# Kernel tuning notes

Hardware: AMD Instinct MI355X
Metric: run time of the kernel (lower is better)

The kernel has to match this reference:

```python
import jax
import jax.numpy as jnp
from jax import lax

D_MODEL = 2048
BATCH = 1
SEQ = 16384
DEPTH = 2

MLA_HEADS = D_MODEL // 256
MLA_NOPE_DIM = 128
MLA_ROPE_DIM = 64
MLA_V_DIM = 128
Q_LORA = D_MODEL // 4
KV_LORA = D_MODEL // 8
SWA_HEADS = D_MODEL // 256
SWA_KV_HEADS = SWA_HEADS // 4
SWA_HEAD_DIM = 128
WINDOW = 128
Q_BLOCK = 128
ROPE_THETA = 10000.0
MLA_OUT = MLA_HEADS * MLA_V_DIM
SWA_OUT = SWA_HEADS * SWA_HEAD_DIM
D_MIX = MLA_OUT + SWA_OUT
C_Q_END = Q_LORA
C_KV_END = C_Q_END + KV_LORA
K_PE_END = C_KV_END + MLA_ROPE_DIM
Q_S_END = K_PE_END + SWA_HEADS * SWA_HEAD_DIM
K_S_END = Q_S_END + SWA_KV_HEADS * SWA_HEAD_DIM
IN_COLS = K_S_END + SWA_KV_HEADS * SWA_HEAD_DIM
D_FF_DENSE = 5632
N_EXPERTS = 8
TOP_K = 2
D_FF_EXPERT = 7168
MOE_BLOCK = 512
N_DENSE = (DEPTH + 1) // 2
N_MOE = DEPTH // 2
ALPHA = (2 * DEPTH) ** 0.25
BETA = (8 * DEPTH) ** -0.25
LN_EPS = 1e-5
RMS_EPS = 1e-6
NEG_INF = -1e30


def layer_norm(x, g, b):
    xf = x.astype(jnp.float32)
    mu = jnp.mean(xf, axis=-1, keepdims=True)
    var = jnp.mean(jnp.square(xf - mu), axis=-1, keepdims=True)
    y = (xf - mu) * lax.rsqrt(var + LN_EPS) * g.astype(jnp.float32) + b.astype(jnp.float32)
    return y.astype(x.dtype)


def rms_norm(x, g):
    xf = x.astype(jnp.float32)
    y = xf * lax.rsqrt(jnp.mean(jnp.square(xf), axis=-1, keepdims=True) + RMS_EPS) * g.astype(jnp.float32)
    return y.astype(x.dtype)


def rope_tables(seq, dim):
    inv_freq = ROPE_THETA ** (-jnp.arange(0, dim, 2, dtype=jnp.float32) / dim)
    ang = jnp.arange(seq, dtype=jnp.float32)[:, None] * inv_freq[None, :]
    return jnp.cos(ang), jnp.sin(ang)


def apply_rope(t, cos, sin):
    tf = t.astype(jnp.float32)
    t1, t2 = jnp.split(tf, 2, axis=-1)
    c = cos[None, :, None, :]
    s = sin[None, :, None, :]
    return jnp.concatenate([t1 * c - t2 * s, t2 * c + t1 * s], axis=-1).astype(t.dtype)


def mla_attention(q_nope, q_pe, k_nope, k_pe, v):
    B, S, H, _ = q_nope.shape
    nb = S // Q_BLOCK
    scale = (MLA_NOPE_DIM + MLA_ROPE_DIM) ** -0.5
    qn = q_nope.reshape(B, nb, Q_BLOCK, H, MLA_NOPE_DIM).transpose(1, 0, 2, 3, 4)
    qp = q_pe.reshape(B, nb, Q_BLOCK, H, MLA_ROPE_DIM).transpose(1, 0, 2, 3, 4)

    def one_block(args):
        qn_b, qp_b = args
        s = (jnp.einsum('bqhd,bkhd->bhqk', qn_b, k_nope, preferred_element_type=jnp.float32)
             + jnp.einsum('bqhr,bkr->bhqk', qp_b, k_pe, preferred_element_type=jnp.float32)) * scale
        p = jax.nn.softmax(s, axis=-1).astype(v.dtype)
        return jnp.einsum('bhqk,bkhv->bqhv', p, v)

    o = lax.map(one_block, (qn, qp))
    return o.transpose(1, 0, 2, 3, 4).reshape(B, S, H, MLA_V_DIM)


def windowed_sink_gqa(q, k, v, sink):
    B, S, Hq, D = q.shape
    Hkv = k.shape[2]
    G = Hq // Hkv
    nb = S // Q_BLOCK
    qb = q.reshape(B, nb, Q_BLOCK, Hkv, G, D)
    pad = ((0, 0), (Q_BLOCK, Q_BLOCK), (0, 0), (0, 0))
    kp = jnp.pad(k, pad).reshape(B, nb + 2, Q_BLOCK, Hkv, D)
    vp = jnp.pad(v, pad).reshape(B, nb + 2, Q_BLOCK, Hkv, D)
    kb = jnp.concatenate([kp[:, :-2], kp[:, 1:-1], kp[:, 2:]], axis=2)
    vb = jnp.concatenate([vp[:, :-2], vp[:, 1:-1], vp[:, 2:]], axis=2)
    blk = jnp.arange(nb)[:, None] * Q_BLOCK
    qpos = blk + jnp.arange(Q_BLOCK)[None, :]
    kpos = blk - Q_BLOCK + jnp.arange(3 * Q_BLOCK)[None, :]
    mask = ((jnp.abs(qpos[:, :, None] - kpos[:, None, :]) <= WINDOW)
            & (kpos[:, None, :] >= 0) & (kpos[:, None, :] < S))
    s = jnp.einsum('bnqhgd,bnkhd->bnhgqk', qb, kb, preferred_element_type=jnp.float32) * (D ** -0.5)
    s = jnp.where(mask[None, :, None, None, :, :], s, NEG_INF)
    sink_f = sink.astype(jnp.float32).reshape(Hkv, G)[None, None, :, :, None, None]
    m = jnp.maximum(jnp.max(s, axis=-1, keepdims=True), sink_f)
    e = jnp.exp(s - m)
    p = (e / (jnp.sum(e, axis=-1, keepdims=True) + jnp.exp(sink_f - m))).astype(v.dtype)
    o = jnp.einsum('bnhgqk,bnkhd->bnqhgd', p, vb)
    return o.reshape(B, S, Hq, D)


def token_mixer(x, w_in, g_cq, w_qb, g_ckv, w_kvb, sink, g_out_mla, g_out_swa, w_out,
                cos_m, sin_m, cos_s, sin_s):
    B, S, _ = x.shape
    proj = x @ w_in
    c_q, c_kv, k_pe, q_s, k_s, v_s = jnp.split(
        proj, [C_Q_END, C_KV_END, K_PE_END, Q_S_END, K_S_END], axis=-1)
    q = (rms_norm(c_q, g_cq) @ w_qb).reshape(B, S, MLA_HEADS, MLA_NOPE_DIM + MLA_ROPE_DIM)
    q_nope = q[..., :MLA_NOPE_DIM]
    q_pe = apply_rope(q[..., MLA_NOPE_DIM:], cos_m, sin_m)
    kv = (rms_norm(c_kv, g_ckv) @ w_kvb).reshape(B, S, MLA_HEADS, MLA_NOPE_DIM + MLA_V_DIM)
    k_nope = kv[..., :MLA_NOPE_DIM]
    v_m = kv[..., MLA_NOPE_DIM:]
    k_pe = apply_rope(k_pe[:, :, None, :], cos_m, sin_m)[:, :, 0, :]
    o_mla = mla_attention(q_nope, q_pe, k_nope, k_pe, v_m).reshape(B, S, MLA_OUT)
    q_s = apply_rope(q_s.reshape(B, S, SWA_HEADS, SWA_HEAD_DIM), cos_s, sin_s)
    k_s = apply_rope(k_s.reshape(B, S, SWA_KV_HEADS, SWA_HEAD_DIM), cos_s, sin_s)
    v_s = v_s.reshape(B, S, SWA_KV_HEADS, SWA_HEAD_DIM)
    o_swa = windowed_sink_gqa(q_s, k_s, v_s, sink).reshape(B, S, SWA_OUT)
    merged = jnp.concatenate([rms_norm(o_mla, g_out_mla), rms_norm(o_swa, g_out_swa)], axis=-1)
    return merged @ w_out


def swiglu(x, wg, wu, wd):
    return (jax.nn.silu(x @ wg) * (x @ wu)) @ wd


def moe_swiglu(x, w_router, wg, wu, wd):
    B, S, D = x.shape
    N = B * S
    NK = N * TOP_K
    xf = x.reshape(N, D)
    logits = (xf @ w_router).astype(jnp.float32)
    top_l, top_e = lax.top_k(logits, TOP_K)
    gates = jax.nn.softmax(top_l, axis=-1).astype(x.dtype)
    flat_e = top_e.reshape(-1)
    flat_tok = jnp.repeat(jnp.arange(N, dtype=jnp.int32), TOP_K)
    flat_g = gates.reshape(-1)
    order = jnp.argsort(flat_e)
    se, stok, sg = flat_e[order], flat_tok[order], flat_g[order]
    counts = jnp.bincount(flat_e, length=N_EXPERTS)
    offs = jnp.cumsum(counts) - counts
    padded = (counts + MOE_BLOCK - 1) // MOE_BLOCK * MOE_BLOCK
    pad_end = jnp.cumsum(padded)
    pad_offs = pad_end - padded
    dest = pad_offs[se] + jnp.arange(NK, dtype=jnp.int32) - offs[se]
    cap = -(-NK // MOE_BLOCK) * MOE_BLOCK + N_EXPERTS * MOE_BLOCK
    n_blk = cap // MOE_BLOCK
    tok_buf = jnp.zeros((cap,), jnp.int32).at[dest].set(stok)
    gate_buf = jnp.zeros((cap,), x.dtype).at[dest].set(sg)
    blk_e = jnp.minimum(jnp.searchsorted(pad_end, jnp.arange(n_blk) * MOE_BLOCK, side='right'),
                        N_EXPERTS - 1).astype(jnp.int32)
    xs = xf[tok_buf].reshape(n_blk, MOE_BLOCK, D)

    def expert_block(args):
        xb, e = args
        return (jax.nn.silu(xb @ wg[e]) * (xb @ wu[e])) @ wd[e]

    ys = lax.map(expert_block, (xs, blk_e)).reshape(cap, D)
    out = jnp.zeros((N, D), x.dtype).at[tok_buf].add(ys * gate_buf[:, None])
    return out.reshape(B, S, D)


def setup_inputs(seed: int = 0) -> dict:
    key = jax.random.key(seed)
    ks = jax.random.split(key, 24)

    def nrm(k, shape, scale):
        return jax.random.normal(k, shape, jnp.float32) * scale

    def gain(k, shape):
        return 1.0 + 0.02 * jax.random.normal(k, shape, jnp.float32)

    x = jax.random.normal(ks[0], (BATCH, SEQ, D_MODEL), jnp.float32)
    v_cols = SWA_KV_HEADS * SWA_HEAD_DIM
    in_scale = jnp.concatenate([jnp.ones((IN_COLS - v_cols,), jnp.float32),
                                jnp.full((v_cols,), BETA, jnp.float32)])
    w_in = nrm(ks[1], (DEPTH, D_MODEL, IN_COLS), D_MODEL ** -0.5) * in_scale
    g_cq = gain(ks[2], (DEPTH, Q_LORA))
    w_qb = nrm(ks[3], (DEPTH, Q_LORA, MLA_HEADS * (MLA_NOPE_DIM + MLA_ROPE_DIM)), Q_LORA ** -0.5)
    g_ckv = gain(ks[4], (DEPTH, KV_LORA))
    kv_scale = jnp.tile(jnp.concatenate([jnp.ones((MLA_NOPE_DIM,), jnp.float32),
                                         jnp.full((MLA_V_DIM,), BETA, jnp.float32)]), MLA_HEADS)
    w_kvb = nrm(ks[5], (DEPTH, KV_LORA, MLA_HEADS * (MLA_NOPE_DIM + MLA_V_DIM)), KV_LORA ** -0.5) * kv_scale
    sink = nrm(ks[6], (DEPTH, SWA_HEADS), 0.5)
    g_out_mla = gain(ks[7], (DEPTH, MLA_OUT))
    g_out_swa = gain(ks[8], (DEPTH, SWA_OUT))
    w_out = nrm(ks[9], (DEPTH, D_MIX, D_MODEL), D_MIX ** -0.5 * BETA)
    ln1_g = gain(ks[10], (DEPTH, D_MODEL))
    ln1_b = nrm(ks[11], (DEPTH, D_MODEL), 0.02)
    dense_wg = nrm(ks[12], (N_DENSE, D_MODEL, D_FF_DENSE), D_MODEL ** -0.5 * BETA)
    dense_wu = nrm(ks[13], (N_DENSE, D_MODEL, D_FF_DENSE), D_MODEL ** -0.5 * BETA)
    dense_wd = nrm(ks[14], (N_DENSE, D_FF_DENSE, D_MODEL), D_FF_DENSE ** -0.5 * BETA)
    router_w = nrm(ks[15], (N_MOE, D_MODEL, N_EXPERTS), D_MODEL ** -0.5)
    moe_wg = nrm(ks[16], (N_MOE, N_EXPERTS, D_MODEL, D_FF_EXPERT), D_MODEL ** -0.5 * BETA)
    moe_wu = nrm(ks[17], (N_MOE, N_EXPERTS, D_MODEL, D_FF_EXPERT), D_MODEL ** -0.5 * BETA)
    moe_wd = nrm(ks[18], (N_MOE, N_EXPERTS, D_FF_EXPERT, D_MODEL), D_FF_EXPERT ** -0.5 * BETA)
    ln2_g = gain(ks[19], (DEPTH, D_MODEL))
    ln2_b = nrm(ks[20], (DEPTH, D_MODEL), 0.02)
# ... rest of the reference not shown
```

## Files before the change

### kernel.hip

```cpp
#include <hip/hip_runtime.h>
#include <cstdio>
#include <cstdint>

#define LAS __attribute__((address_space(3)))
#define GAS __attribute__((address_space(1)))
typedef unsigned short bf16_t;
typedef short bf16x8 __attribute__((ext_vector_type(8)));
typedef short s16x4 __attribute__((ext_vector_type(4)));
typedef float f32x4 __attribute__((ext_vector_type(4)));
typedef float f32x16 __attribute__((ext_vector_type(16)));
typedef unsigned u32x4 __attribute__((ext_vector_type(4)));
typedef unsigned u32x2 __attribute__((ext_vector_type(2)));

constexpr int S = 16384, D = 2048, DEPTH = 2;
constexpr int IN_COLS = 2368, IN_PAD = 2560, QCOLS = 1536, KVCOLS = 2048, QLORA = 512, KVLORA = 256;
constexpr int FF = 5632, FFE = 7168, NE = 8;
constexpr int MOE_ROWS = 34816;
constexpr float ALPHA = 1.41421356237309515f, LN_EPS = 1e-5f, RMS_EPS = 1e-6f;
constexpr float SCALE_MLA = 0.07216878364870322f, SCALE_SWA = 0.08838834764831845f;

__device__ __forceinline__ unsigned cvt_pk_bf16(float lo, float hi) { unsigned r; asm volatile("v_cvt_pk_bf16_f32 %0, %1, %2" : "=v"(r) : "v"(lo), "v"(hi)); return r; }

__device__ __forceinline__ unsigned pk_fp8x4(float a, float b, float c, float d) { int w = 0; w = __builtin_amdgcn_cvt_pk_fp8_f32(a, b, w, false); w = __builtin_amdgcn_cvt_pk_fp8_f32(c, d, w, true); return (unsigned)w; }
typedef int v6i32 __attribute__((ext_vector_type(6)));
// ... 19 lines not shown
constexpr size_t WS_COSM = 1 * MiB, WS_SINM = 3 * MiB, WS_COSS = 5 * MiB, WS_SINS = 9 * MiB;
constexpr size_t WS_PARTQ = 13 * MiB, WS_PARTKV = 14 * MiB, WS_PARTO = 15 * MiB;
constexpr size_t WS_SEL = 16 * MiB, WS_GATE = WS_SEL + 128 * 1024, WS_DEST = WS_GATE + 128 * 1024, WS_WGCNT = WS_DEST + 128 * 1024, WS_MOEMETA = WS_WGCNT + 32 * 1024, WS_ST1 = WS_MOEMETA + 4096, WS_ST2 = WS_ST1 + 128 * 1024;
constexpr size_t WS_W = 17 * MiB;
constexpr size_t SZ_WIN = (size_t)IN_PAD * D * 2, SZ_WQ = (size_t)QCOLS * QLORA * 2, SZ_WKV = (size_t)KVCOLS * KVLORA * 2, SZ_WOUT = (size_t)D * D * 2;
constexpr size_t WS_WIN = WS_W, WS_WQ = WS_WIN + 2 * SZ_WIN, WS_WKV = WS_WQ + 2 * SZ_WQ, WS_WOUT = WS_WKV + 2 * SZ_WKV;
constexpr size_t WS_WGU = WS_WOUT + 2 * SZ_WOUT, WS_WD = WS_WGU + (size_t)2 * FF * D, WS_WMGU = WS_WD + (size_t)D * FF;
constexpr size_t WS_WMD = WS_WMGU + (size_t)NE * 2 * FFE * D, WS_XA = WS_WMD + (size_t)NE * D * FFE;
constexpr size_t WS_XB = WS_XA + (size_t)S * D * 4, WS_X8 = WS_XB + (size_t)S * D * 2, WS_SCR = WS_X8 + (size_t)S * D;
constexpr size_t WS_CQ = WS_SCR, WS_CKV = WS_CQ + (size_t)S * 512 * 2, WS_KPE = WS_CKV + (size_t)S * 256 * 2, WS_QS = WS_KPE + (size_t)S * 64 * 2;
constexpr size_t WS_KS = WS_QS + (size_t)S * 1024 * 2, WS_VS = WS_KS + (size_t)S * 256 * 2, WS_Q = WS_VS + (size_t)S * 256 * 2, WS_KV = WS_Q + (size_t)S * QCOLS * 2;
constexpr size_t WS_OBUF = WS_KV + (size_t)S * KVCOLS * 2, WS_ATT_END = WS_OBUF + (size_t)S * D * 2;
constexpr size_t WS_XS = WS_SCR, WS_H = WS_XS + (size_t)MOE_ROWS * D * 2, WS_END0 = WS_H + (size_t)MOE_ROWS * FFE, WS_END = WS_END0 > WS_ATT_END ? WS_END0 : WS_ATT_END;
constexpr size_t WS_YP = (WS_END + 255) / 256 * 256, WS_END2 = WS_YP + (size_t)7 * 128 * 65536 * 2;
constexpr size_t WS_VT = (WS_END2 + 255) / 256 * 256, WS_END3 = WS_VT + (size_t)8 * 128 * S;
constexpr size_t WS_KN8 = (WS_END3 + 255) / 256 * 256, WS_END4 = WS_KN8 + (size_t)S * 512;
constexpr size_t WS_TAILMAP = WS_CTL + 512 * 1024;
static_assert(WS_H + (size_t)S * FF <= WS_END, "scratch union");
static_assert(WS_WIN % 256 == 0 && WS_XA % 256 == 0 && WS_H % 256 == 0 && WS_Q % 256 == 0, "alignment");
constexpr int CW_TMO = 0, CW_BAR = 4096;

#define XB_TMO      128
#define XB_XCNT(j)  (256  + 64 * (j))
#define XB_XSUB(j)  (1280 + 64 * (j))
#define XB_XGEN(j)  (2304 + 64 * (j))
#define XB_TOP      3328
#define XB_TOPGEN   3392
#define XCD_BAR_WORDS 3456
#define XB_SPIN_CAP (1u << 18)
__device__ __forceinline__ unsigned xb_ld(unsigned* p)              { return __hip_atomic_load(p, __ATOMIC_RELAXED, __HIP_MEMORY_SCOPE_AGENT); }
__device__ __forceinline__ unsigned xb_add(unsigned* p, unsigned v) { return __hip_atomic_fetch_add(p, v, __ATOMIC_RELAXED, __HIP_MEMORY_SCOPE_AGENT); }
// ... 298 lines not shown
        const int row0 = u.pm * BM + wr * 64 + fr;
        float rs[2][4];
#pragma unroll
        for (int ai = 0; ai < 2; ++ai)
#pragma unroll
            for (int m = 0; m < 4; ++m) { const f32x4* p = (const f32x4*)(partq + (size_t)(row0 + ai * HALF + m * 16) * 16); const f32x4 s = (p[0] + p[1]) + (p[2] + p[3]);
                rs[ai][m] = 1.0f / sqrtf(((s[0] + s[1]) + (s[2] + s[3])) * (1.0f / 512.0f) + RMS_EPS); }
#pragma unroll
        for (int bj = 0; bj < 2; ++bj) {
            const int tc0 = u.aux * BM + bj * HALF + wc * 32 + fq * 8, head = tc0 / 192, j = tc0 - head * 192;
            if (j < 128) {
#pragma unroll
                for (int ai = 0; ai < 2; ++ai)
#pragma unroll
                    for (int m = 0; m < 4; ++m) { const int row = row0 + ai * HALF + m * 16; const f32x4 qa = acc[ai][bj][m][0] * rs[ai][m], qb = acc[ai][bj][m][1] * rs[ai][m];
                        if (j < 64) { u32x2 w; w.x = pk_fp8x4(qa[0], qa[1], qa[2], qa[3]); w.y = pk_fp8x4(qb[0], qb[1], qb[2], qb[3]);
                            *(u32x2*)((unsigned char*)(q + (size_t)row * QCOLS + head * 192 + 128) + 64 + j) = w; }
                        else *(u32x4*)(q + (size_t)row * QCOLS + tc0) = pack8(rmant(qa), rmant(qb)); }
            } else {
                const int g = (j - 128) >> 3, col = head * 192 + 128 + 4 * g;
#pragma unroll
                for (int ai = 0; ai < 2; ++ai)
#pragma unroll
                    for (int m = 0; m < 4; ++m) { const int row = row0 + ai * HALF + m * 16; const f32x4 x1 = acc[ai][bj][m][0] * rs[ai][m], x2 = acc[ai][bj][m][1] * rs[ai][m];
                        const f32x4 c = *(const f32x4*)(cosm + (size_t)row * 32 + 4 * g), s = *(const f32x4*)(sinm + (size_t)row * 32 + 4 * g);
                        const f32x4 r1 = x1 * c - x2 * s, r2 = x2 * c + x1 * s; unsigned char* q8 = (unsigned char*)(q + (size_t)row * QCOLS + head * 192 + 128) + 4 * g;
                        *(unsigned*)q8 = pk_fp8x4(r1[0], r1[1], r1[2], r1[3]); *(unsigned*)(q8 + 32) = pk_fp8x4(r2[0], r2[1], r2[2], r2[3]); }
            }
        }
    }
};
struct EpiKV {
    static constexpr int MID_T = -1;
    static constexpr bool PERM = true;
    bf16_t* kv; const float* partkv; unsigned char* vt; unsigned char* kn8;
    __device__ __forceinline__ void operator()(const f32x4 (&acc)[2][2][4][2], const Unit& u, int wr, int wc, int fr, int fq) const {
        const int row0 = u.pm * BM + wr * 64 + fr;
#pragma unroll
        for (int ai = 0; ai < 2; ++ai)
#pragma unroll
            for (int m = 0; m < 4; ++m) { const int row = row0 + ai * HALF + m * 16; const f32x4* p = (const f32x4*)(partkv + (size_t)row * 8); const f32x4 s = p[0] + p[1];
                const float rs = 1.0f / sqrtf(((s[0] + s[1]) + (s[2] + s[3])) * (1.0f / 256.0f) + RMS_EPS);
                { const f32x4 ka = acc[ai][0][m][0] * rs, kb_ = acc[ai][0][m][1] * rs; const int c = wc * 32 + fq * 8;
                  if (wc < 2) { u32x2 w; w.x = pk_fp8x4(ka[0], ka[1], ka[2], ka[3]); w.y = pk_fp8x4(kb_[0], kb_[1], kb_[2], kb_[3]); *(u32x2*)(kn8 + (size_t)row * 512 + u.aux * 64 + c) = w; }
                  else *(u32x4*)(kv + (size_t)row * KVCOLS + u.aux * BM + c) = pack8(rmant(ka), rmant(kb_)); }
                { const f32x4 v0 = acc[ai][1][m][0] * rs, v1 = acc[ai][1][m][1] * rs; const unsigned w0 = pk_fp8x4(v0[0], v0[1], v0[2], v0[3]), w1 = pk_fp8x4(v1[0], v1[1], v1[2], v1[3]);
                  unsigned char* o = vt + ((size_t)(u.aux * 128 + wc * 32 + fq * 8)) * S + row;
#pragma unroll
                  for (int i = 0; i < 4; ++i) { o[(size_t)i * S] = (unsigned char)(w0 >> (8 * i)); o[(size_t)(4 + i) * S] = (unsigned char)(w1 >> (8 * i)); } } }
    }
};
struct EpiResid {
    static constexpr int MID_T = -1;
    static constexpr bool PERM = true;
    const float* xin; float* y; float sc;
    __device__ __forceinline__ void operator()(const f32x4 (&acc)[2][2][4][2], const Unit& u, int wr, int wc, int fr, int fq) const {
        const int row0 = u.pm * BM + wr * 64 + fr;
#pragma unroll
        for (int ai = 0; ai < 2; ++ai)
#pragma unroll
// ... 155 lines not shown
constexpr int OFF_V = 0, OFF_K = 3 * SHM_V, OFF_P = OFF_K + 2 * SHM_K,     OFF_WS = OFF_P + 2 * SHM_P, OFF_QP = OFF_WS + NW * 64 * 4, SHM_ATTN = OFF_QP + NW * 4096;
typedef LAS const char* lptr;
typedef short v4i16_t __attribute__((ext_vector_type(4)));
#define SBAR() __builtin_amdgcn_sched_barrier(0)
#define PIN(x) asm volatile("" : "+v"(x))
__device__ __forceinline__ int crow(int r, int hi) { return (r & 3) + 8 * (r >> 2) + 4 * hi; }
__device__ __forceinline__ bf16x8 ldk(lptr p) { return *(const LAS bf16x8*)p; }
__device__ __forceinline__ s16x4 vtr(lptr p) { return __builtin_bit_cast(s16x4, __builtin_amdgcn_ds_read_tr16_b64_v4i16((LAS v4i16_t*)p)); }
__device__ __forceinline__ int v_st(int k, int c) { const int kk = (k & ~0xC) | ((k & 4) << 1) | ((k & 8) >> 1); return ((kk >> 3) * 4 + (c >> 5)) * 512 + ((kk & 7) * 32 + (c & 31)) * 2; }
__device__ __forceinline__ int v_rd_base(int lane) { return ((lane & 3) << 3) | (((lane >> 2) & 3) << 6) | (((lane >> 4) & 1) << 5) | (((lane >> 5) & 1) << 8); }
__device__ __forceinline__ bf16x8 pk4(float a0, float a1, float a2, float a3, float a4, float a5, float a6, float a7) {
  const unsigned x0 = cvt_pk_bf16(a0, a1), x1 = cvt_pk_bf16(a2, a3), y0 = cvt_pk_bf16(a4, a5), y1 = cvt_pk_bf16(a6, a7);
  auto r0 = __builtin_amdgcn_permlane32_swap(x0, y0, false, false); auto r1 = __builtin_amdgcn_permlane32_swap(x1, y1, false, false);
  u32x4 w = {r0[0], r1[0], r0[1], r1[1]}; return __builtin_bit_cast(bf16x8, w);
}
constexpr int PD = 3;
constexpr int KP8 = 144;
template <bool R8> __device__ __forceinline__ bf16x8 kfrag(lptr kb, int n) { const int d0 = n >> 1, h = n & 1; return R8 ? ldk(kb + h * (32 * KP8) + d0 * 32) : ldk(kb + h * (32 * 272) + d0 * 32); }
typedef int v8i32_t __attribute__((ext_vector_type(8)));
__device__ __forceinline__ v8i32_t cat8(const bf16x8 a, const bf16x8 b) { return __builtin_bit_cast(v8i32_t, __builtin_shufflevector(__builtin_bit_cast(u32x4, a), __builtin_bit_cast(u32x4, b), 0, 1, 2, 3, 4, 5, 6, 7)); }
template <int NQ, bool DO_QK, bool DO_FIN>
__device__ __forceinline__ void phaseA(f32x16& C0, f32x16& C1, const f32x16& P0, const f32x16& P1, float alphaP, float& l_reg, bf16x8 (&pa)[4],
                                       lptr kb, lptr nb, lptr pb, const bf16x8 (&rqn)[2], const bf16x8 (&rq)[2], const bf16x8 (&qr)[8]) {
  constexpr bool R8 = NQ > 8;
  constexpr int NN = R8 ? 8 : 16, NF = NN + (R8 ? 4 : 0);
  float s0 = 0.f, s1 = 0.f, s2 = 0.f, s3 = 0.f;
  bf16x8 f[NN + PD]; bf16x8 ra[4][2]; u32x4 pw[2] = {};
  if (DO_QK) {
#pragma unroll
    for (int n = 0; n < PD; ++n) f[n] = kfrag<R8>(kb, n);
  }
#pragma unroll
  for (int n = 0; n < NF; ++n) {
    if (DO_QK) {
      if (n < NN) {
        if (n + PD < NN) f[n + PD] = kfrag<R8>(kb, n + PD);
        if (R8) { if (n == 2) { ra[0][0] = ldk(nb); ra[0][1] = ldk(nb + 16); } if (n == 4) { ra[1][0] = ldk(nb + 32 * PPITCH); ra[1][1] = ldk(nb + 32 * PPITCH + 16); }
                  if (n == 6) { ra[2][0] = ldk(pb); ra[2][1] = ldk(pb + 16); } if (n == 7) { ra[3][0] = ldk(pb + 32 * PPITCH); ra[3][1] = ldk(pb + 32 * PPITCH + 16); } }
        const bf16x8 qf = qr[(R8 ? 4 : 0) + (n >> 1)];
        if (n == 0)            C0 = __builtin_amdgcn_mfma_f32_32x32x16_bf16(f[n], qf, f32x16{}, 0, 0, 0);
        else if (n == 1)       C1 = __builtin_amdgcn_mfma_f32_32x32x16_bf16(f[n], qf, f32x16{}, 0, 0, 0);
        else if ((n & 1) == 0) C0 = __builtin_amdgcn_mfma_f32_32x32x16_bf16(f[n], qf, C0, 0, 0, 0);
        else                   C1 = __builtin_amdgcn_mfma_f32_32x32x16_bf16(f[n], qf, C1, 0, 0, 0);
      } else if (R8) {
        const int h = n - NN;
        if (h == 0)      C0 = __builtin_amdgcn_mfma_scale_f32_32x32x64_f8f6f4(cat8(ra[0][0], ra[0][1]), cat8(rqn[0], rqn[1]), C0, 0, 0, 0, 0x7F7F7F7F, 0, 0x7F7F7F7F);
        else if (h == 1) C1 = __builtin_amdgcn_mfma_scale_f32_32x32x64_f8f6f4(cat8(ra[1][0], ra[1][1]), cat8(rqn[0], rqn[1]), C1, 0, 0, 0, 0x7F7F7F7F, 0, 0x7F7F7F7F);
        else if (h == 2) C0 = __builtin_amdgcn_mfma_scale_f32_32x32x64_f8f6f4(cat8(ra[2][0], ra[2][1]), cat8(rq[0], rq[1]), C0, 0, 0, 0, 0x7F7F7F7F, 0, 0x7F7F7F7F);
        else             C1 = __builtin_amdgcn_mfma_scale_f32_32x32x64_f8f6f4(cat8(ra[3][0], ra[3][1]), cat8(rq[0], rq[1]), C1, 0, 0, 0, 0x7F7F7F7F, 0, 0x7F7F7F7F);
      }
    }
    if (DO_FIN) {
#pragma unroll
      for (int e = n * 32 / NF; e < (n + 1) * 32 / NF; ++e) { const float v = e < 16 ? P0[e & 15] : P1[e & 15]; if ((e & 3) == 0) s0 += v; else if ((e & 3) == 1) s1 += v; else if ((e & 3) == 2) s2 += v; else s3 += v; }
      PIN(s0); PIN(s1); PIN(s2); PIN(s3);
      if (R8) {
        if (n == NF / 8 || n == 3 * NF / 8 || n == 5 * NF / 8 || n == 7 * NF / 8) {
          const int m = (n == NF / 8) ? 0 : (n == 3 * NF / 8) ? 1 : (n == 5 * NF / 8) ? 2 : 3;
          const unsigned X = pk_fp8x4(P0[4 * m], P0[4 * m + 1], P0[4 * m + 2], P0[4 * m + 3]), Y = pk_fp8x4(P1[4 * m], P1[4 * m + 1], P1[4 * m + 2], P1[4 * m + 3]);
          auto r = __builtin_amdgcn_permlane32_swap(X, Y, false, false);
          pw[m >> 1][2 * (m & 1)] = r[0]; pw[m >> 1][2 * (m & 1) + 1] = r[1]; PIN(pw[m >> 1]);
          if (m == 1) pa[0] = __builtin_bit_cast(bf16x8, pw[0]);
          if (m == 3) pa[1] = __builtin_bit_cast(bf16x8, pw[1]);
        }
// ... 54 lines not shown
  }
}

template <int DQK, bool MASK, int LDQ, int LDK, int LDP, int LDV, int LDO>
__device__ __forceinline__ void attn_body(const bf16_t* __restrict__ Qb, const bf16_t* __restrict__ Kb, const unsigned char* __restrict__ Kn8, const bf16_t* __restrict__ Pb, const bf16_t* __restrict__ Vb,
                                          bf16_t* __restrict__ Ob, float* __restrict__ ssq, int q0, int kstart, int NT, float scale, float sink_raw, LAS char* lds) {
  constexpr int NQ = DQK / 16;
  constexpr bool R8 = NQ > 8;
  const float Cs = scale * 1.4426950408889634f, thr_raw = (R8 ? THR8 : THR) / scale;
  const int tid = tid_opaque(), wid = tid >> 6, lane = tid & 63, r32 = lane & 31, hi = lane >> 5;
  LAS char* V_lds = lds + OFF_V; LAS char* K_lds = lds + OFF_K; LAS char* P_lds = lds + OFF_P;
  LAS float* ws = (LAS float*)(lds + OFF_WS) + wid * 64; LAS float* li_l = ws; LAS float* al_l = ws + 32;
  float m_reg = MASK ? sink_raw : -1e30f, l_reg = MASK ? 1.f : 0.f; f32x16 o[4] = {}; bf16x8 qr[8];
  const bf16_t* Qw = Qb + (long)(wid * QBLK + r32) * LDQ + hi * 8;
  LAS char* Qp = lds + OFF_QP + wid * 4096 + lane * 16;
#pragma unroll
  for (int d0 = (NQ > 8 ? 4 : 0); d0 < 8; ++d0) qr[d0] = *reinterpret_cast<const bf16x8*>(Qw + d0 * 16);
  bf16x8 rq[2] = {}, rqn[2] = {};
  if (NQ > 8) {
    const unsigned char* q8 = (const unsigned char*)(Qb + (long)(wid * QBLK + r32) * LDQ + 128) + hi * 32;
    rq[0] = *reinterpret_cast<const bf16x8*>(q8); rq[1] = *reinterpret_cast<const bf16x8*>(q8 + 16);
    rqn[0] = *reinterpret_cast<const bf16x8*>(q8 + 64); rqn[1] = *reinterpret_cast<const bf16x8*>(q8 + 80);
  }
  const int sr = tid >> 4, sc = (tid & 15) * 8, vst0 = v_st(sr, sc), vst1 = v_st(32 + sr, sc);
  const int pr = tid >> 3, pc = (tid & 7) * 8;
  LAS char* N_lds = lds + OFF_QP;
  const lptr kb0 = R8 ? (lptr)K_lds + r32 * KP8 + hi * 16 : (lptr)K_lds + r32 * 272 + hi * 16, nb0 = (lptr)N_lds + r32 * PPITCH + hi * 32, pb0 = (lptr)P_lds + r32 * PPITCH + hi * 32, vb0 = R8 ? (lptr)V_lds + r32 * VPITCH + hi * 32 : (lptr)V_lds + v_rd_base(lane);
  const int qi = q0 + wid * QBLK + r32;
  bf16x8 vs0, vs1, ks0, ks1; u32x2 ps0, kn0;
  const unsigned voff0 = sr * LDV + sc, voff1 = (32 + sr) * LDV + sc, koff0 = sr * LDK + sc, koff1 = (32 + sr) * LDK + sc, poff = pr * LDP + pc, voff8 = (unsigned)(tid >> 2) * LDV + (tid & 3) * 16, koff8 = pr * LDK + 64 + pc;
#define SLOAD(k0) do { const bf16_t* Kt = Kb + (long)(k0) * LDK; \
    if (R8) { vs0 = *reinterpret_cast<const bf16x8*>((const unsigned char*)Vb + (long)(k0) + voff8); } \
    else { const bf16_t* Vt = Vb + (long)(k0) * LDV; vs0 = *reinterpret_cast<const bf16x8*>(Vt + voff0); vs1 = *reinterpret_cast<const bf16x8*>(Vt + voff1); } \
    if (R8) { ks0 = *reinterpret_cast<const bf16x8*>(Kt + koff8); kn0 = *reinterpret_cast<const u32x2*>(Kn8 + (long)((k0) + pr) * 512 + pc); } \
    else { ks0 = *reinterpret_cast<const bf16x8*>(Kt + koff0); ks1 = *reinterpret_cast<const bf16x8*>(Kt + koff1); } \
    if (NQ > 8) { const unsigned char* Pt = (const unsigned char*)Pb + (long)(k0) * LDP; ps0 = *reinterpret_cast<const u32x2*>(Pt + poff); } } while (0)
#define SWRITE(kb_, vo_) do { if (R8) { *(LAS bf16x8*)(V_lds + (vo_) + (tid >> 2) * VPITCH + (tid & 3) * 16) = vs0; } else { *(LAS bf16x8*)(V_lds + (vo_) + vst0) = vs0; *(LAS bf16x8*)(V_lds + (vo_) + vst1) = vs1; } \
    if (R8) { *(LAS bf16x8*)(K_lds + (kb_) * SHM_K + pr * KP8 + pc * 2) = ks0; *(LAS u32x2*)(N_lds + (kb_) * SHM_P + pr * PPITCH + pc) = kn0; } \
    else { *(LAS bf16x8*)(K_lds + (kb_) * SHM_K + sr * 272 + sc * 2) = ks0; *(LAS bf16x8*)(K_lds + (kb_) * SHM_K + (32 + sr) * 272 + sc * 2) = ks1; } \
    if (NQ > 8) *(LAS u32x2*)(P_lds + (kb_) * SHM_P + pr * PPITCH + pc) = ps0; } while (0)
#define SWAIT() asm volatile("s_waitcnt vmcnt(0)" ::: "memory")
#define RESC(a) do { if (__any((a) < 1.f)) { if (R8) { _Pragma("unroll") for (int d = 0; d < 4; ++d) o[d] *= (a); } else { if (hi == 0) al_l[r32] = (a); asm volatile("s_waitcnt lgkmcnt(0)" ::: "memory"); \
    _Pragma("unroll") for (int d = 0; d < 4; ++d) _Pragma("unroll") for (int r = 0; r < 16; ++r) o[d][r] *= al_l[crow(r, hi)]; } } } while (0)
#define ROTV() do { const int t_ = vprev; vprev = vcur; vcur = vnext; vnext = t_; } while (0)
  f32x16 pA0, pA1, pB0, pB1; float alA = 1.f, alB = 1.f; bf16x8 pa[4];
  int vprev = 0, vcur = SHM_V, vnext = 2 * SHM_V;
  SLOAD(kstart); SWAIT(); SWRITE(0, 0); __syncthreads();
  SLOAD(kstart + KVBLK);
  phaseA<NQ, true, false>(pA0, pA1, pA0, pA1, 1.f, l_reg, pa, kb0, nb0, pb0, rqn, rq, qr);
  SWAIT(); SWRITE(1, SHM_V);
  phaseB<R8, MASK, false, true>(o, pa, pA0, pA1, m_reg, alA, vb0, Cs, thr_raw, qi, kstart, hi);
  __syncthreads();
  for (int j = 1; j + 1 < NT; j += 2) {
    SBAR(); SLOAD(kstart + (j + 1) * KVBLK); SBAR();
    phaseA<NQ, true, true>(pB0, pB1, pA0, pA1, alA, l_reg, pa, kb0 + SHM_K, nb0 + SHM_P, pb0 + SHM_P, rqn, rq, qr);
    SWAIT(); SWRITE(0, vnext);
    phaseB<R8, MASK, true, true>(o, pa, pB0, pB1, m_reg, alB, vb0 + vprev, Cs, thr_raw, qi, kstart + j * KVBLK, hi);
    RESC(alB); ROTV(); __syncthreads();
    SBAR(); if (j + 2 < NT) SLOAD(kstart + (j + 2) * KVBLK); SBAR();
    phaseA<NQ, true, true>(pA0, pA1, pB0, pB1, alB, l_reg, pa, kb0, nb0, pb0, rqn, rq, qr);
    if (j + 2 < NT) { SWAIT(); SWRITE(1, vnext); }
    phaseB<R8, MASK, true, true>(o, pa, pA0, pA1, m_reg, alA, vb0 + vprev, Cs, thr_raw, qi, kstart + (j + 1) * KVBLK, hi);
    RESC(alA); ROTV(); __syncthreads();
  }
  SBAR(); phaseA<NQ, true, true>(pB0, pB1, pA0, pA1, alA, l_reg, pa, kb0 + SHM_K, nb0 + SHM_P, pb0 + SHM_P, rqn, rq, qr);
  phaseB<R8, MASK, true, true>(o, pa, pB0, pB1, m_reg, alB, vb0 + vprev, Cs, thr_raw, qi, kstart + (NT - 1) * KVBLK, hi);
  RESC(alB); ROTV();
  phaseA<NQ, false, true>(pA0, pA1, pB0, pB1, alB, l_reg, pa, kb0, nb0, pb0, rqn, rq, qr);
  phaseB<R8, MASK, true, false>(o, pa, pA0, pA1, m_reg, alA, vb0 + vprev, Cs, thr_raw, qi, 0, hi);
  if (R8) {
    const float rl = __builtin_amdgcn_rcpf(l_reg); float sq = 0.f; bf16_t* Orow = Ob + (long)(wid * QBLK + r32) * LDO + 4 * hi;
#pragma unroll
    for (int db = 0; db < 4; ++db)
#pragma unroll
      for (int g = 0; g < 4; ++g) { const float v0 = o[db][4 * g] * rl, v1 = o[db][4 * g + 1] * rl, v2 = o[db][4 * g + 2] * rl, v3 = o[db][4 * g + 3] * rl; sq += (v0 * v0 + v1 * v1) + (v2 * v2 + v3 * v3);
        u32x2 w; w.x = cvt_pk_bf16(v0, v1); w.y = cvt_pk_bf16(v2, v3); *(u32x2*)(Orow + db * 32 + 8 * g) = w; }
    auto rr = __builtin_amdgcn_permlane32_swap(__float_as_uint(sq), __float_as_uint(sq), false, false); sq = __uint_as_float(rr[0]) + __uint_as_float(rr[1]);
    if (hi == 0) ssq[(long)(wid * QBLK + r32) * 16] = sq;
  } else {
  if (hi == 0) li_l[r32] = l_reg; asm volatile("s_waitcnt lgkmcnt(0)" ::: "memory");
  bf16_t* Ow = Ob + (long)(wid * QBLK) * LDO;
#pragma unroll
  for (int r = 0; r < 16; ++r) { const int orow = crow(r, hi); const float rl = __builtin_amdgcn_rcpf(li_l[orow]); float sq = 0.f;
// ... 328 lines not shown
          pg8::gemm_phase<pg8::EpiQ, pg8::TableOrder, true, true>(lds, g, To, E); }
        { pg8::TableOrder To{utab + 128, __builtin_amdgcn_readfirstlane(ucnt[2])};
          pg8::Gemm g{WSP(const bf16_t, WS_CKV), WSP(const bf16_t, WS_WKV + L * SZ_WKV), KVLORA};
          pg8::EpiKV E{WSP(bf16_t, WS_KV), WSP(const float, WS_PARTKV), WSP(unsigned char, WS_VT), WSP(unsigned char, WS_KN8)};
          pg8::gemm_phase<pg8::EpiKV, pg8::TableOrder, true, true>(lds, g, To, E); }
    }
    SEAM(pb + 1);
    if (IN(pb + 2)) {
        const int G = gridDim.x, bx = blockIdx.x;
        const int slot = bx % 3; bool pending = true;
        for (int step = 0; ; ++step) {
            const int u = bx + step * G; const bool more = u < 512;
            if (pending && (step == slot || !more)) { moe_conv_burst(args, lds, L, DEPTH); pending = false; }
            if (!more) break;
            const int r = u / 256, c = u % 256, head = 4 * r + ((c & 7) >> 1), qblk = (c >> 3) + 32 * (c & 1);
            att::attn_body<192, false, QCOLS, KVCOLS, 64, S, D>(WSP(const bf16_t, WS_Q) + (size_t)qblk * 256 * QCOLS + head * 192, WSP(const bf16_t, WS_KV) + head * 256, WSP(const unsigned char, WS_KN8) + head * 64, WSP(const bf16_t, WS_KPE),
                (const bf16_t*)(args.ws + WS_VT + (size_t)head * 128 * S), WSP(bf16_t, WS_OBUF) + (size_t)qblk * 256 * D + head * 128, WSP(float, WS_PARTO) + (size_t)qblk * 256 * 16 + head, qblk * 256, 0, S / 64, SCALE_MLA, 0.f, (LAS char*)lds);
        }
        for (int u = bx; u < 512; u += G) {
            const int head = u >> 6, qblk = u & 63;
            int t0 = 4 * qblk - 2, t1 = 4 * qblk + 5; if (t0 < 0) t0 = 0; if (t1 > S / 64 - 1) t1 = S / 64 - 1;
            const float sk = (args.in[6] + L * 8)[head];
            att::attn_body<128, true, 1024, 256, 64, 256, D>(WSP(const bf16_t, WS_QS) + (size_t)qblk * 256 * 1024 + head * 128, WSP(const bf16_t, WS_KS) + (head >> 2) * 128, nullptr, nullptr, WSP(const bf16_t, WS_VS) + (head >> 2) * 128,
                WSP(bf16_t, WS_OBUF) + (size_t)qblk * 256 * D + 1024 + head * 128, WSP(float, WS_PARTO) + (size_t)qblk * 256 * 16 + 8 + head, qblk * 256, t0 * 64, t1 - t0 + 1, SCALE_SWA, sk / SCALE_SWA, (LAS char*)lds);
        }
    }
    SEAM(pb + 2);
    if (IN(pb + 4)) {
        const int G = gridDim.x, bx = blockIdx.x;
        pg8::Gemm g{WSP(const bf16_t, WS_OBUF), WSP(const bf16_t, WS_WOUT + L * SZ_WOUT), D}; pg8::StaticOrder So; So.init(S, D, G, bx);
        if constexpr (L == 0) { pg8::EpiOutProj<false> E{args.in[0], WSP(float, WS_XA), WSP(const float, WS_PARTO), nullptr, nullptr, nullptr}; pg8::gemm_phase<pg8::EpiOutProj<false>, pg8::StaticOrder, true, true>(lds, g, So, E); }
// ... 219 lines not shown
```

Before: 5.212 ms.

## Move MLA nope QK dot product fully to FP8 with error-compensated query split

The MLA key nope part was stored half in FP8 and half in bf16. It is now stored entirely as FP8 in the kn8 buffer, with row pitch doubled to 1024. The query nope part is written as two FP8 terms, a quantised value and a residual correction term (2q - dq), which are paired with alternating key tiles. The QK phase for the R8 path now issues six scaled FP8 MFMAs in place of bf16 MFMAs plus FP8 tail MFMAs, and drops the separate N_lds staging. The aim is fewer MFMA instructions and less key bandwidth per tile, at the risk of lower precision in the attention logits.

```diff
diff --git a/kernel.hip b/kernel.hip
--- a/kernel.hip
+++ b/kernel.hip
@@ -57,7 +57,7 @@
 constexpr size_t WS_XS = WS_SCR, WS_H = WS_XS + (size_t)MOE_ROWS * D * 2, WS_END0 = WS_H + (size_t)MOE_ROWS * FFE, WS_END = WS_END0 > WS_ATT_END ? WS_END0 : WS_ATT_END;
 constexpr size_t WS_YP = (WS_END + 255) / 256 * 256, WS_END2 = WS_YP + (size_t)7 * 128 * 65536 * 2;
 constexpr size_t WS_VT = (WS_END2 + 255) / 256 * 256, WS_END3 = WS_VT + (size_t)8 * 128 * S;
-constexpr size_t WS_KN8 = (WS_END3 + 255) / 256 * 256, WS_END4 = WS_KN8 + (size_t)S * 512;
+constexpr size_t WS_KN8 = (WS_END3 + 255) / 256 * 256, WS_END4 = WS_KN8 + (size_t)S * 1024;
 constexpr size_t WS_TAILMAP = WS_CTL + 512 * 1024;
 static_assert(WS_H + (size_t)S * FF <= WS_END, "scratch union");
 static_assert(WS_WIN % 256 == 0 && WS_XA % 256 == 0 && WS_H % 256 == 0 && WS_Q % 256 == 0, "alignment");
@@ -386,9 +386,13 @@
                 for (int ai = 0; ai < 2; ++ai)
 #pragma unroll
                     for (int m = 0; m < 4; ++m) { const int row = row0 + ai * HALF + m * 16; const f32x4 qa = acc[ai][bj][m][0] * rs[ai][m], qb = acc[ai][bj][m][1] * rs[ai][m];
-                        if (j < 64) { u32x2 w; w.x = pk_fp8x4(qa[0], qa[1], qa[2], qa[3]); w.y = pk_fp8x4(qb[0], qb[1], qb[2], qb[3]);
-                            *(u32x2*)((unsigned char*)(q + (size_t)row * QCOLS + head * 192 + 128) + 64 + j) = w; }
-                        else *(u32x4*)(q + (size_t)row * QCOLS + tc0) = pack8(rmant(qa), rmant(qb)); }
+                        { u32x2 w; w.x = pk_fp8x4(qa[0], qa[1], qa[2], qa[3]); w.y = pk_fp8x4(qb[0], qb[1], qb[2], qb[3]);
+                          unsigned char* slot = (unsigned char*)(q + (size_t)row * QCOLS + head * 192); const int jj = j & 63;
+                          *(u32x2*)(slot + (j < 64 ? 320 : 128) + jj) = w;
+                          const f32x4 da = {__builtin_amdgcn_cvt_f32_fp8((int)w.x, 0), __builtin_amdgcn_cvt_f32_fp8((int)w.x, 1), __builtin_amdgcn_cvt_f32_fp8((int)w.x, 2), __builtin_amdgcn_cvt_f32_fp8((int)w.x, 3)};
+                          const f32x4 db = {__builtin_amdgcn_cvt_f32_fp8((int)w.y, 0), __builtin_amdgcn_cvt_f32_fp8((int)w.y, 1), __builtin_amdgcn_cvt_f32_fp8((int)w.y, 2), __builtin_amdgcn_cvt_f32_fp8((int)w.y, 3)};
+                          const f32x4 ea = qa + qa - da, eb = qb + qb - db; u32x2 w2; w2.x = pk_fp8x4(ea[0], ea[1], ea[2], ea[3]); w2.y = pk_fp8x4(eb[0], eb[1], eb[2], eb[3]);
+                          *(u32x2*)(slot + (j < 64 ? 0 : 64) + jj) = w2; } }
             } else {
                 const int g = (j - 128) >> 3, col = head * 192 + 128 + 4 * g;
 #pragma unroll
@@ -414,8 +418,7 @@
             for (int m = 0; m < 4; ++m) { const int row = row0 + ai * HALF + m * 16; const f32x4* p = (const f32x4*)(partkv + (size_t)row * 8); const f32x4 s = p[0] + p[1];
                 const float rs = 1.0f / sqrtf(((s[0] + s[1]) + (s[2] + s[3])) * (1.0f / 256.0f) + RMS_EPS);
                 { const f32x4 ka = acc[ai][0][m][0] * rs, kb_ = acc[ai][0][m][1] * rs; const int c = wc * 32 + fq * 8;
-                  if (wc < 2) { u32x2 w; w.x = pk_fp8x4(ka[0], ka[1], ka[2], ka[3]); w.y = pk_fp8x4(kb_[0], kb_[1], kb_[2], kb_[3]); *(u32x2*)(kn8 + (size_t)row * 512 + u.aux * 64 + c) = w; }
-                  else *(u32x4*)(kv + (size_t)row * KVCOLS + u.aux * BM + c) = pack8(rmant(ka), rmant(kb_)); }
+                  u32x2 w; w.x = pk_fp8x4(ka[0], ka[1], ka[2], ka[3]); w.y = pk_fp8x4(kb_[0], kb_[1], kb_[2], kb_[3]); *(u32x2*)(kn8 + (size_t)row * 1024 + u.aux * 128 + c) = w; }
                 { const f32x4 v0 = acc[ai][1][m][0] * rs, v1 = acc[ai][1][m][1] * rs; const unsigned w0 = pk_fp8x4(v0[0], v0[1], v0[2], v0[3]), w1 = pk_fp8x4(v1[0], v1[1], v1[2], v1[3]);
                   unsigned char* o = vt + ((size_t)(u.aux * 128 + wc * 32 + fq * 8)) * S + row;
 #pragma unroll
@@ -601,40 +604,45 @@
   auto r0 = __builtin_amdgcn_permlane32_swap(x0, y0, false, false); auto r1 = __builtin_amdgcn_permlane32_swap(x1, y1, false, false);
   u32x4 w = {r0[0], r1[0], r0[1], r1[1]}; return __builtin_bit_cast(bf16x8, w);
 }
-constexpr int PD = 3;
+constexpr int PD = 2;
 constexpr int KP8 = 144;
 template <bool R8> __device__ __forceinline__ bf16x8 kfrag(lptr kb, int n) { const int d0 = n >> 1, h = n & 1; return R8 ? ldk(kb + h * (32 * KP8) + d0 * 32) : ldk(kb + h * (32 * 272) + d0 * 32); }
 typedef int v8i32_t __attribute__((ext_vector_type(8)));
 __device__ __forceinline__ v8i32_t cat8(const bf16x8 a, const bf16x8 b) { return __builtin_bit_cast(v8i32_t, __builtin_shufflevector(__builtin_bit_cast(u32x4, a), __builtin_bit_cast(u32x4, b), 0, 1, 2, 3, 4, 5, 6, 7)); }
 template <int NQ, bool DO_QK, bool DO_FIN>
 __device__ __forceinline__ void phaseA(f32x16& C0, f32x16& C1, const f32x16& P0, const f32x16& P1, float alphaP, float& l_reg, bf16x8 (&pa)[4],
-                                       lptr kb, lptr nb, lptr pb, const bf16x8 (&rqn)[2], const bf16x8 (&rq)[2], const bf16x8 (&qr)[8]) {
+                                       lptr kb, lptr pb, const bf16x8 (&q0)[2], const bf16x8 (&q1)[2], const bf16x8 (&rq)[2], const bf16x8 (&qr)[8]) {
   constexpr bool R8 = NQ > 8;
-  constexpr int NN = R8 ? 8 : 16, NF = NN + (R8 ? 4 : 0);
+  constexpr int NN = R8 ? 0 : 16, NF = R8 ? 6 : 16;
   float s0 = 0.f, s1 = 0.f, s2 = 0.f, s3 = 0.f;
-  bf16x8 f[NN + PD]; bf16x8 ra[4][2]; u32x4 pw[2] = {};
+  bf16x8 f[NN + PD]; bf16x8 fa[6][2]; u32x4 pw[2] = {};
+  auto afrag = [&](int i, bf16x8 (&d)[2]) { const int blk = i >> 1, h = i & 1; const lptr p = blk < 2 ? kb + h * (32 * KP8) + blk * 64 : pb + h * (32 * PPITCH); d[0] = ldk(p); d[1] = ldk(p + 16); };
   if (DO_QK) {
-#pragma unroll
-    for (int n = 0; n < PD; ++n) f[n] = kfrag<R8>(kb, n);
+    if (R8) { afrag(0, fa[0]); afrag(1, fa[1]); }
+    else {
+#pragma unroll
+      for (int n = 0; n < PD; ++n) f[n] = kfrag<false>(kb, n);
+    }
   }
 #pragma unroll
   for (int n = 0; n < NF; ++n) {
     if (DO_QK) {
-      if (n < NN) {
-        if (n + PD < NN) f[n + PD] = kfrag<R8>(kb, n + PD);
-        if (R8) { if (n == 2) { ra[0][0] = ldk(nb); ra[0][1] = ldk(nb + 16); } if (n == 4) { ra[1][0] = ldk(nb + 32 * PPITCH); ra[1][1] = ldk(nb + 32 * PPITCH + 16); }
-                  if (n == 6) { ra[2][0] = ldk(pb); ra[2][1] = ldk(pb + 16); } if (n == 7) { ra[3][0] = ldk(pb + 32 * PPITCH); ra[3][1] = ldk(pb + 32 * PPITCH + 16); } }
-        const bf16x8 qf = qr[(R8 ? 4 : 0) + (n >> 1)];
+      if (R8) {
+        if (n + 2 < 6) afrag(n + 2, fa[n + 2]);
+        const int blk = n >> 1;
+        const v8i32_t b = blk == 0 ? cat8(q0[0], q0[1]) : blk == 1 ? cat8(q1[0], q1[1]) : cat8(rq[0], rq[1]);
+        const v8i32_t a = cat8(fa[n][0], fa[n][1]);
+        if (n == 0)            C0 = __builtin_amdgcn_mfma_scale_f32_32x32x64_f8f6f4(a, b, f32x16{}, 0, 0, 0, 0x7F7F7F7F, 0, 0x7F7F7F7F);
+        else if (n == 1)       C1 = __builtin_amdgcn_mfma_scale_f32_32x32x64_f8f6f4(a, b, f32x16{}, 0, 0, 0, 0x7F7F7F7F, 0, 0x7F7F7F7F);
+        else if ((n & 1) == 0) C0 = __builtin_amdgcn_mfma_scale_f32_32x32x64_f8f6f4(a, b, C0, 0, 0, 0, 0x7F7F7F7F, 0, 0x7F7F7F7F);
+        else                   C1 = __builtin_amdgcn_mfma_scale_f32_32x32x64_f8f6f4(a, b, C1, 0, 0, 0, 0x7F7F7F7F, 0, 0x7F7F7F7F);
+      } else {
+        if (n + PD < NN) f[n + PD] = kfrag<false>(kb, n + PD);
+        const bf16x8 qf = qr[n >> 1];
         if (n == 0)            C0 = __builtin_amdgcn_mfma_f32_32x32x16_bf16(f[n], qf, f32x16{}, 0, 0, 0);
         else if (n == 1)       C1 = __builtin_amdgcn_mfma_f32_32x32x16_bf16(f[n], qf, f32x16{}, 0, 0, 0);
         else if ((n & 1) == 0) C0 = __builtin_amdgcn_mfma_f32_32x32x16_bf16(f[n], qf, C0, 0, 0, 0);
         else                   C1 = __builtin_amdgcn_mfma_f32_32x32x16_bf16(f[n], qf, C1, 0, 0, 0);
-      } else if (R8) {
-        const int h = n - NN;
-        if (h == 0)      C0 = __builtin_amdgcn_mfma_scale_f32_32x32x64_f8f6f4(cat8(ra[0][0], ra[0][1]), cat8(rqn[0], rqn[1]), C0, 0, 0, 0, 0x7F7F7F7F, 0, 0x7F7F7F7F);
-        else if (h == 1) C1 = __builtin_amdgcn_mfma_scale_f32_32x32x64_f8f6f4(cat8(ra[1][0], ra[1][1]), cat8(rqn[0], rqn[1]), C1, 0, 0, 0, 0x7F7F7F7F, 0, 0x7F7F7F7F);
-        else if (h == 2) C0 = __builtin_amdgcn_mfma_scale_f32_32x32x64_f8f6f4(cat8(ra[2][0], ra[2][1]), cat8(rq[0], rq[1]), C0, 0, 0, 0, 0x7F7F7F7F, 0, 0x7F7F7F7F);
-        else             C1 = __builtin_amdgcn_mfma_scale_f32_32x32x64_f8f6f4(cat8(ra[3][0], ra[3][1]), cat8(rq[0], rq[1]), C1, 0, 0, 0, 0x7F7F7F7F, 0, 0x7F7F7F7F);
       }
     }
     if (DO_FIN) {
@@ -719,29 +727,33 @@
   float m_reg = MASK ? sink_raw : -1e30f, l_reg = MASK ? 1.f : 0.f; f32x16 o[4] = {}; bf16x8 qr[8];
   const bf16_t* Qw = Qb + (long)(wid * QBLK + r32) * LDQ + hi * 8;
   LAS char* Qp = lds + OFF_QP + wid * 4096 + lane * 16;
-#pragma unroll
-  for (int d0 = (NQ > 8 ? 4 : 0); d0 < 8; ++d0) qr[d0] = *reinterpret_cast<const bf16x8*>(Qw + d0 * 16);
-  bf16x8 rq[2] = {}, rqn[2] = {};
+  if (NQ <= 8) {
+#pragma unroll
+    for (int d0 = 0; d0 < 8; ++d0) qr[d0] = *reinterpret_cast<const bf16x8*>(Qw + d0 * 16);
+  }
+  bf16x8 rq[2] = {}, qa0[2] = {}, qa1[2] = {}, qb0[2] = {}, qb1[2] = {};
   if (NQ > 8) {
-    const unsigned char* q8 = (const unsigned char*)(Qb + (long)(wid * QBLK + r32) * LDQ + 128) + hi * 32;
-    rq[0] = *reinterpret_cast<const bf16x8*>(q8); rq[1] = *reinterpret_cast<const bf16x8*>(q8 + 16);
-    rqn[0] = *reinterpret_cast<const bf16x8*>(q8 + 64); rqn[1] = *reinterpret_cast<const bf16x8*>(q8 + 80);
+    const unsigned char* q8 = (const unsigned char*)(Qb + (long)(wid * QBLK + r32) * LDQ) + hi * 32;
+    rq[0]  = *reinterpret_cast<const bf16x8*>(q8 + 256); rq[1]  = *reinterpret_cast<const bf16x8*>(q8 + 272);
+    qa0[0] = *reinterpret_cast<const bf16x8*>(q8 + 320); qa0[1] = *reinterpret_cast<const bf16x8*>(q8 + 336);
+    qa1[0] = *reinterpret_cast<const bf16x8*>(q8 + 128); qa1[1] = *reinterpret_cast<const bf16x8*>(q8 + 144);
+    qb0[0] = *reinterpret_cast<const bf16x8*>(q8);       qb0[1] = *reinterpret_cast<const bf16x8*>(q8 + 16);
+    qb1[0] = *reinterpret_cast<const bf16x8*>(q8 + 64);  qb1[1] = *reinterpret_cast<const bf16x8*>(q8 + 80);
   }
   const int sr = tid >> 4, sc = (tid & 15) * 8, vst0 = v_st(sr, sc), vst1 = v_st(32 + sr, sc);
   const int pr = tid >> 3, pc = (tid & 7) * 8;
-  LAS char* N_lds = lds + OFF_QP;
-  const lptr kb0 = R8 ? (lptr)K_lds + r32 * KP8 + hi * 16 : (lptr)K_lds + r32 * 272 + hi * 16, nb0 = (lptr)N_lds + r32 * PPITCH + hi * 32, pb0 = (lptr)P_lds + r32 * PPITCH + hi * 32, vb0 = R8 ? (lptr)V_lds + r32 * VPITCH + hi * 32 : (lptr)V_lds + v_rd_base(lane);
+  const lptr kb0 = R8 ? (lptr)K_lds + r32 * KP8 + hi * 32 : (lptr)K_lds + r32 * 272 + hi * 16, pb0 = (lptr)P_lds + r32 * PPITCH + hi * 32, vb0 = R8 ? (lptr)V_lds + r32 * VPITCH + hi * 32 : (lptr)V_lds + v_rd_base(lane);
   const int qi = q0 + wid * QBLK + r32;
-  bf16x8 vs0, vs1, ks0, ks1; u32x2 ps0, kn0;
+  bf16x8 vs0, vs1, ks0, ks1; u32x2 ps0;
   const unsigned voff0 = sr * LDV + sc, voff1 = (32 + sr) * LDV + sc, koff0 = sr * LDK + sc, koff1 = (32 + sr) * LDK + sc, poff = pr * LDP + pc, voff8 = (unsigned)(tid >> 2) * LDV + (tid & 3) * 16, koff8 = pr * LDK + 64 + pc;
 #define SLOAD(k0) do { const bf16_t* Kt = Kb + (long)(k0) * LDK; \
     if (R8) { vs0 = *reinterpret_cast<const bf16x8*>((const unsigned char*)Vb + (long)(k0) + voff8); } \
     else { const bf16_t* Vt = Vb + (long)(k0) * LDV; vs0 = *reinterpret_cast<const bf16x8*>(Vt + voff0); vs1 = *reinterpret_cast<const bf16x8*>(Vt + voff1); } \
-    if (R8) { ks0 = *reinterpret_cast<const bf16x8*>(Kt + koff8); kn0 = *reinterpret_cast<const u32x2*>(Kn8 + (long)((k0) + pr) * 512 + pc); } \
+    if (R8) { ks0 = *reinterpret_cast<const bf16x8*>(Kn8 + (long)((k0) + pr) * 1024 + pc * 2); } \
     else { ks0 = *reinterpret_cast<const bf16x8*>(Kt + koff0); ks1 = *reinterpret_cast<const bf16x8*>(Kt + koff1); } \
     if (NQ > 8) { const unsigned char* Pt = (const unsigned char*)Pb + (long)(k0) * LDP; ps0 = *reinterpret_cast<const u32x2*>(Pt + poff); } } while (0)
 #define SWRITE(kb_, vo_) do { if (R8) { *(LAS bf16x8*)(V_lds + (vo_) + (tid >> 2) * VPITCH + (tid & 3) * 16) = vs0; } else { *(LAS bf16x8*)(V_lds + (vo_) + vst0) = vs0; *(LAS bf16x8*)(V_lds + (vo_) + vst1) = vs1; } \
-    if (R8) { *(LAS bf16x8*)(K_lds + (kb_) * SHM_K + pr * KP8 + pc * 2) = ks0; *(LAS u32x2*)(N_lds + (kb_) * SHM_P + pr * PPITCH + pc) = kn0; } \
+    if (R8) { *(LAS bf16x8*)(K_lds + (kb_) * SHM_K + pr * KP8 + pc * 2) = ks0; } \
     else { *(LAS bf16x8*)(K_lds + (kb_) * SHM_K + sr * 272 + sc * 2) = ks0; *(LAS bf16x8*)(K_lds + (kb_) * SHM_K + (32 + sr) * 272 + sc * 2) = ks1; } \
     if (NQ > 8) *(LAS u32x2*)(P_lds + (kb_) * SHM_P + pr * PPITCH + pc) = ps0; } while (0)
 #define SWAIT() asm volatile("s_waitcnt vmcnt(0)" ::: "memory")
@@ -752,26 +764,26 @@
   int vprev = 0, vcur = SHM_V, vnext = 2 * SHM_V;
   SLOAD(kstart); SWAIT(); SWRITE(0, 0); __syncthreads();
   SLOAD(kstart + KVBLK);
-  phaseA<NQ, true, false>(pA0, pA1, pA0, pA1, 1.f, l_reg, pa, kb0, nb0, pb0, rqn, rq, qr);
+  phaseA<NQ, true, false>(pA0, pA1, pA0, pA1, 1.f, l_reg, pa, kb0, pb0, qa0, qa1, rq, qr);
   SWAIT(); SWRITE(1, SHM_V);
   phaseB<R8, MASK, false, true>(o, pa, pA0, pA1, m_reg, alA, vb0, Cs, thr_raw, qi, kstart, hi);
   __syncthreads();
   for (int j = 1; j + 1 < NT; j += 2) {
     SBAR(); SLOAD(kstart + (j + 1) * KVBLK); SBAR();
-    phaseA<NQ, true, true>(pB0, pB1, pA0, pA1, alA, l_reg, pa, kb0 + SHM_K, nb0 + SHM_P, pb0 + SHM_P, rqn, rq, qr);
+    phaseA<NQ, true, true>(pB0, pB1, pA0, pA1, alA, l_reg, pa, kb0 + SHM_K, pb0 + SHM_P, qb0, qb1, rq, qr);
     SWAIT(); SWRITE(0, vnext);
     phaseB<R8, MASK, true, true>(o, pa, pB0, pB1, m_reg, alB, vb0 + vprev, Cs, thr_raw, qi, kstart + j * KVBLK, hi);
     RESC(alB); ROTV(); __syncthreads();
     SBAR(); if (j + 2 < NT) SLOAD(kstart + (j + 2) * KVBLK); SBAR();
-    phaseA<NQ, true, true>(pA0, pA1, pB0, pB1, alB, l_reg, pa, kb0, nb0, pb0, rqn, rq, qr);
+    phaseA<NQ, true, true>(pA0, pA1, pB0, pB1, alB, l_reg, pa, kb0, pb0, qa0, qa1, rq, qr);
     if (j + 2 < NT) { SWAIT(); SWRITE(1, vnext); }
     phaseB<R8, MASK, true, true>(o, pa, pA0, pA1, m_reg, alA, vb0 + vprev, Cs, thr_raw, qi, kstart + (j + 1) * KVBLK, hi);
     RESC(alA); ROTV(); __syncthreads();
   }
-  SBAR(); phaseA<NQ, true, true>(pB0, pB1, pA0, pA1, alA, l_reg, pa, kb0 + SHM_K, nb0 + SHM_P, pb0 + SHM_P, rqn, rq, qr);
+  SBAR(); phaseA<NQ, true, true>(pB0, pB1, pA0, pA1, alA, l_reg, pa, kb0 + SHM_K, pb0 + SHM_P, qb0, qb1, rq, qr);
   phaseB<R8, MASK, true, true>(o, pa, pB0, pB1, m_reg, alB, vb0 + vprev, Cs, thr_raw, qi, kstart + (NT - 1) * KVBLK, hi);
   RESC(alB); ROTV();
-  phaseA<NQ, false, true>(pA0, pA1, pB0, pB1, alB, l_reg, pa, kb0, nb0, pb0, rqn, rq, qr);
+  phaseA<NQ, false, true>(pA0, pA1, pB0, pB1, alB, l_reg, pa, kb0, pb0, qa0, qa1, rq, qr);
   phaseB<R8, MASK, true, false>(o, pa, pA0, pA1, m_reg, alA, vb0 + vprev, Cs, thr_raw, qi, 0, hi);
   if (R8) {
     const float rl = __builtin_amdgcn_rcpf(l_reg); float sq = 0.f; bf16_t* Orow = Ob + (long)(wid * QBLK + r32) * LDO + 4 * hi;
@@ -1130,7 +1142,7 @@
             if (pending && (step == slot || !more)) { moe_conv_burst(args, lds, L, DEPTH); pending = false; }
             if (!more) break;
             const int r = u / 256, c = u % 256, head = 4 * r + ((c & 7) >> 1), qblk = (c >> 3) + 32 * (c & 1);
-            att::attn_body<192, false, QCOLS, KVCOLS, 64, S, D>(WSP(const bf16_t, WS_Q) + (size_t)qblk * 256 * QCOLS + head * 192, WSP(const bf16_t, WS_KV) + head * 256, WSP(const unsigned char, WS_KN8) + head * 64, WSP(const bf16_t, WS_KPE),
+            att::attn_body<192, false, QCOLS, KVCOLS, 64, S, D>(WSP(const bf16_t, WS_Q) + (size_t)qblk * 256 * QCOLS + head * 192, WSP(const bf16_t, WS_KV) + head * 256, WSP(const unsigned char, WS_KN8) + head * 128, WSP(const bf16_t, WS_KPE),
                 (const bf16_t*)(args.ws + WS_VT + (size_t)head * 128 * S), WSP(bf16_t, WS_OBUF) + (size_t)qblk * 256 * D + head * 128, WSP(float, WS_PARTO) + (size_t)qblk * 256 * 16 + head, qblk * 256, 0, S / 64, SCALE_MLA, 0.f, (LAS char*)lds);
         }
         for (int u = bx; u < 512; u += G) {
```

After: 4.923 ms, median of 2. -5.5%, faster.
